# Performance work log

Measured on AMD Instinct MI355X. Metric: run time of the kernel, lower is better.

## Reference

```python
"""Two-layer hybrid decoder trunk with parallel head groups (Hymba-style) and adaLN conditioning.

Each layer is one mixer sub-layer with sandwich RMSNorm and adaLN shift/scale/gate from c:
  h   = RMSNorm_pre(x) * (1 + scale(c)) + shift(c)
  u   = h @ W_in                    (one combined projection, columns split among all head groups)
  y   = concat[FoX(8 heads), RWKV-7(4 heads), MultiPool(4 groups)] * SiLU(gate cols)
  x   = x + gate(c) * RMSNorm_post(y @ W_out)
All mixers are causal (position t reads positions <= t).

Inputs:  x (BATCH, SEQ, D_MODEL) float32, c (BATCH, D_MODEL) float32, per-layer weights stacked on a
         leading DEPTH axis.
Output:  (BATCH, SEQ, D_MODEL)
"""
import jax, jax.numpy as jnp
from jax import lax
import numpy as np

D_MODEL = 1024
BATCH = 8
SEQ = 4096
DEPTH = 2

HEAD_DIM = 64
FOX_HEADS = 8
FOX_W = FOX_HEADS * HEAD_DIM
RWKV_HEADS = 4
RWKV_W = RWKV_HEADS * HEAD_DIM
POOL_GROUPS = 4
POOL_GROUP_DIM = 64
POOL_W = POOL_GROUPS * POOL_GROUP_DIM
POOL_WINDOWS = (2, 4, 8, 16)
D_MIX = FOX_W + RWKV_W + POOL_W
RWKV_DECAY_RANK = 64
RWKV_ICL_RANK = 64
RWKV_SHIFT_W = 3 * RWKV_W + RWKV_DECAY_RANK + RWKV_ICL_RANK
Q_BLOCK = 128
NORM_EPS = 1e-6
RWKV_GN_EPS = 64e-5
DECAY_SCALE = float(np.exp(-0.5))
IN_SPLITS = (FOX_W, FOX_W, FOX_W, FOX_HEADS, RWKV_SHIFT_W, POOL_W, D_MIX)
D_IN = int(sum(IN_SPLITS))
IN_IDX = [int(i) for i in np.cumsum(IN_SPLITS)[:-1]]
RWKV_IDX = [int(i) for i in np.cumsum((RWKV_W, RWKV_W, RWKV_W, RWKV_DECAY_RANK))]


def rms_norm(z, g):
    zf = z.astype(jnp.float32)
    y = zf * lax.rsqrt(jnp.mean(zf * zf, axis=-1, keepdims=True) + NORM_EPS)
    return (y * g.astype(jnp.float32)).astype(z.dtype)


def token_shift(z):
    return jnp.pad(z, ((0, 0), (1, 0), (0, 0)))[:, :-1]


def fox_attention(q, k, v, f_logit, q_gain, k_gain, f_bias):
    """Forgetting attention: softmax(q k^T / sqrt(d) + cum[t] - cum[s]) over s <= t, 128-query blocks."""
    B, S, _ = q.shape

    def heads(z):
        return z.reshape(B, S, FOX_HEADS, HEAD_DIM).transpose(0, 2, 1, 3)

    qh = rms_norm(heads(q), q_gain).astype(jnp.float32) * (HEAD_DIM ** -0.5)
    kh = rms_norm(heads(k), k_gain).astype(jnp.float32)
    vh = heads(v).astype(jnp.float32)
    log_f = jax.nn.log_sigmoid((f_logit + f_bias).astype(jnp.float32))
    cum = jnp.cumsum(log_f, axis=1).transpose(0, 2, 1)
    outs = []
    for i in range(S // Q_BLOCK):
        q0 = i * Q_BLOCK
        L = q0 + Q_BLOCK
        s = jnp.einsum('bhqd,bhkd->bhqk', qh[:, :, q0:L], kh[:, :, :L])
        s = s + cum[:, :, q0:L, None] - cum[:, :, None, :L]
        causal = jnp.arange(L)[None, :] <= (q0 + jnp.arange(Q_BLOCK))[:, None]
        p = jax.nn.softmax(jnp.where(causal, s, -jnp.inf), axis=-1)
        outs.append(jnp.einsum('bhqk,bhkd->bhqd', p, vh[:, :, :L]))
    o = jnp.concatenate(outs, axis=2)
    return o.transpose(0, 2, 1, 3).reshape(B, S, FOX_W).astype(q.dtype)


def rwkv7_time_mix(z, mu, w0, w2, a0, a2, k_k, k_a, r_k, ln_g, ln_b):
    """RWKV-7 time mixing on the projected columns z (B,S,RWKV_SHIFT_W).
    State S (per head, N_v x N_k): S_t = S_{t-1} (diag(w_t) - kk^T (a*kk)) + v_t^T k_t ; o_t = S_t r_t."""
    B, S, _ = z.shape
    zf = z.astype(jnp.float32)
    zf = zf + (token_shift(zf) - zf) * mu.astype(jnp.float32)
    r, k, v, wd, ad = jnp.split(zf, RWKV_IDX, axis=-1)
    log_w = -DECAY_SCALE * jax.nn.sigmoid(w0 + jnp.tanh(wd) @ w2)
    a = jax.nn.sigmoid(a0 + ad @ a2)
    kk = (k * k_k).reshape(B, S, RWKV_HEADS, HEAD_DIM)
    kk = kk / jnp.maximum(jnp.linalg.norm(kk, axis=-1, keepdims=True), 1e-12)
    k = k * (1.0 + (a - 1.0) * k_a)

    def hd(t):
        return t.reshape(B, S, RWKV_HEADS, HEAD_DIM)

    rh, kh, vh, ah = hd(r), hd(k), hd(v), hd(a)
    wh = jnp.exp(hd(log_w))
    xs = tuple(t.transpose(1, 0, 2, 3) for t in (rh, wh, kh, vh, kk, ah))

    def step(state, inp):
        r_t, w_t, k_t, v_t, kk_t, a_t = inp
        sa = jnp.einsum('bhij,bhj->bhi', state, -kk_t)
        state = (state * w_t[:, :, None, :]
                 + sa[..., :, None] * (kk_t * a_t)[:, :, None, :]
                 + v_t[..., :, None] * k_t[:, :, None, :])
        return state, jnp.einsum('bhij,bhj->bhi', state, r_t)

    state0 = jnp.zeros((B, RWKV_HEADS, HEAD_DIM, HEAD_DIM), jnp.float32)
    _, o = lax.scan(step, state0, xs)
    o = o.transpose(1, 0, 2, 3)
    mean = jnp.mean(o, axis=-1, keepdims=True)
    var = jnp.mean(jnp.square(o - mean), axis=-1, keepdims=True)
    o = ((o - mean) * lax.rsqrt(var + RWKV_GN_EPS)).reshape(B, S, RWKV_W) * ln_g + ln_b
    bonus = jnp.sum(rh * kh * r_k, axis=-1, keepdims=True) * vh
    return (o + bonus.reshape(B, S, RWKV_W)).astype(z.dtype)


def trailing_mean(z, w):
    """Mean of z over positions max(0, t-w+1)..t via cumulative sums; z (B,S,C)."""
    S = z.shape[1]
    cs = jnp.pad(jnp.cumsum(z, axis=1), ((0, 0), (1, 0), (0, 0)))
    upper = cs[:, 1:]
    lower = jnp.pad(cs, ((0, 0), (w - 1, 0), (0, 0)))[:, :S]
    count = jnp.minimum(jnp.arange(S) + 1, w).astype(jnp.float32)
    return (upper - lower) / count[None, :, None]


def multiscale_pool(p, pool_w, pool_scale):
    """PoolFormer-style causal pooling: group g uses window POOL_WINDOWS[g]; (mean - token), per-group linear, per-channel scale."""
    B, S, _ = p.shape
    pf = p.astype(jnp.float32).reshape(B, S, POOL_GROUPS, POOL_GROUP_DIM)
    pooled = jnp.stack([trailing_mean(pf[:, :, g], w) - pf[:, :, g]
                        for g, w in enumerate(POOL_WINDOWS)], axis=2)
    y = jnp.einsum('bsgc,gcd->bsgd', pooled, pool_w.astype(jnp.float32))
    return (y.reshape(B, S, POOL_W) * pool_scale).astype(p.dtype)


def setup_inputs(seed: int = 0) -> dict:
    key = jax.random.key(seed)
    ks = jax.random.split(key, 24)
    nrm = lambda k, shape: jax.random.normal(k, shape, jnp.float32)
    L, D = DEPTH, D_MODEL
    return {
        "x": nrm(ks[0], (BATCH, SEQ, D)),
        "c": nrm(ks[1], (BATCH, D)),
        "ada_w": nrm(ks[2], (L, D, 3 * D)) * D ** -0.5,
        "ada_b": nrm(ks[3], (L, 3 * D)) * 0.02,
        "norm_pre": 1.0 + 0.05 * nrm(ks[4], (L, D)),
        "norm_post": 1.0 + 0.05 * nrm(ks[5], (L, D)),
        "w_in": nrm(ks[6], (L, D, D_IN)) * D ** -0.5,
        "fox_q_gain": 1.0 + 0.05 * nrm(ks[7], (L, HEAD_DIM)),
        "fox_k_gain": 1.0 + 0.05 * nrm(ks[8], (L, HEAD_DIM)),
        "fox_f_bias": 2.0 + 0.5 * nrm(ks[9], (L, FOX_HEADS)),
        "rwkv_mu": jax.random.uniform(ks[10], (L, RWKV_SHIFT_W), jnp.float32),
        "rwkv_w0": 0.5 * nrm(ks[11], (L, RWKV_W)),
        "rwkv_w2": nrm(ks[12], (L, RWKV_DECAY_RANK, RWKV_W)) * 0.1,
        "rwkv_a0": 0.1 * nrm(ks[13], (L, RWKV_W)),
        "rwkv_a2": nrm(ks[14], (L, RWKV_ICL_RANK, RWKV_W)) * 0.1,
        "rwkv_k_k": 0.85 + 0.05 * nrm(ks[15], (L, RWKV_W)),
        "rwkv_k_a": 1.0 + 0.05 * nrm(ks[16], (L, RWKV_W)),
        "rwkv_r_k": 0.1 * nrm(ks[17], (L, RWKV_HEADS, HEAD_DIM)),
        "rwkv_ln_g": 1.0 + 0.05 * nrm(ks[18], (L, RWKV_W)),
        "rwkv_ln_b": 0.02 * nrm(ks[19], (L, RWKV_W)),
        "pool_w": nrm(ks[20], (L, POOL_GROUPS, POOL_GROUP_DIM, POOL_GROUP_DIM)) * POOL_GROUP_DIM ** -0.5,
        "pool_scale": 1.0 + 0.1 * nrm(ks[21], (L, POOL_W)),
        "w_out": nrm(ks[22], (L, D_MIX, D)) * D_MIX ** -0.5,
    }


def reference(x, c, ada_w, ada_b, norm_pre, norm_post, w_in, fox_q_gain, fox_k_gain, fox_f_bias,
              rwkv_mu, rwkv_w0, rwkv_w2, rwkv_a0, rwkv_a2, rwkv_k_k, rwkv_k_a, rwkv_r_k,
              rwkv_ln_g, rwkv_ln_b, pool_w, pool_scale, w_out):
    for l in range(DEPTH):
        mod = jax.nn.silu(c) @ ada_w[l] + ada_b[l]
        shift, scale, gate = jnp.split(mod[:, None, :], 3, axis=-1)
        h = rms_norm(x, norm_pre[l]) * (1.0 + scale) + shift
        u = h @ w_in[l]
        q, k, v, f_logit, z_rwkv, p_pool, g = jnp.split(u, IN_IDX, axis=-1)
        y_fox = fox_attention(q, k, v, f_logit, fox_q_gain[l], fox_k_gain[l], fox_f_bias[l])
        y_rwkv = rwkv7_time_mix(z_rwkv, rwkv_mu[l], rwkv_w0[l], rwkv_w2[l], rwkv_a0[l], rwkv_a2[l],
                                rwkv_k_k[l], rwkv_k_a[l], rwkv_r_k[l], rwkv_ln_g[l], rwkv_ln_b[l])
        y_pool = multiscale_pool(p_pool, pool_w[l], pool_scale[l])
        y = jnp.concatenate([y_fox, y_rwkv, y_pool], axis=-1) * jax.nn.silu(g)
        x = x + gate * rms_norm(y @ w_out[l], norm_post[l])
    return x
```

## Files before the change

kernel.hip:

```cpp
#include <hip/hip_runtime.h>
#include <hip/hip_bf16.h>
#include <cstdio>
#include <cstdint>

constexpr int NB = 8, SEQ = 4096, DM = 1024, MTOK = NB * SEQ, NL = 2;
constexpr int D_IN = 3720, NU = 3840;
constexpr int UQ = 0, UK = 512, UV = 1024, UR = 1536  , UP = 2432  , UG = 2688  , UF = 3712  ;
constexpr int SQ = 0, SF = 1536, SR = 1544, SP = 2440, SG = 2696;
constexpr float C2 = 0.125f * 1.4426950408889634f;
constexpr float LOG2E = 1.4426950408889634f;
constexpr float DECAY_SCALE = 0.6065306597126334f;

typedef unsigned short bf16_t;
typedef short bf16x8 __attribute__((ext_vector_type(8)));
typedef float f32x4 __attribute__((ext_vector_type(4)));
typedef unsigned u32x4 __attribute__((ext_vector_type(4)));
typedef unsigned u32x2 __attribute__((ext_vector_type(2)));

__device__ __forceinline__ unsigned f2bf(float f) { unsigned u = __builtin_bit_cast(unsigned, f); return (u + 0x7fffu + ((u >> 16) & 1u)) >> 16; }
__device__ __forceinline__ unsigned pk2(float lo, float hi) { return f2bf(lo) | (f2bf(hi) << 16); }
__device__ __forceinline__ float bf2f(unsigned short b) { return __builtin_bit_cast(float, (unsigned)b << 16); }
__device__ __forceinline__ float bflo(unsigned w) { return __builtin_bit_cast(float, w << 16); }
__device__ __forceinline__ float bfhi(unsigned w) { return __builtin_bit_cast(float, w & 0xffff0000u); }
__device__ __forceinline__ float sigmoidf_(float x) { return 1.f / (1.f + __expf(-x)); }
// ... 109 lines not shown
typedef short bf16x8 __attribute__((ext_vector_type(8)));
typedef float f32x4 __attribute__((ext_vector_type(4)));
typedef unsigned u32x4 __attribute__((ext_vector_type(4)));
constexpr int BM = 256, BK = 64, HALF = 128, HTB = HALF * BK * 2  , STAGE_BYTES = 8 * HTB, NXCD = 8, WGM = 8;

__host__ __device__ __forceinline__ int lds_byte(int r, int c) { const int st = (r >> 4) * 2 + (c >> 5), rr = r & 15, cc = c & 31, ob = rr * 64 + cc * 2; return st * 1024 + (ob ^ (((ob >> 9) & 1) << 5)); }
__host__ __device__ __forceinline__ void stage_rc(int b, int& R, int& C) { const int st = b / 1024, sb = b % 1024, swz = sb ^ (((sb >> 9) & 1) << 5); R = (st >> 1) * 16 + swz / 64; C = (st & 1) * 32 + (swz % 64) / 2; }
__host__ __device__ __forceinline__ int perm32(int rho) { const int n = rho >> 4, i = rho & 15; return 8 * (i >> 2) + 4 * n + (i & 3); }

struct Unit { int pm, pn; };
struct Gemm { const bf16_t* A; const bf16_t* Bt; int M, N, K; };

struct StaticOrder {
    int nM, nN, nwg, G, c;
    __host__ __device__ void init(int M, int N, int G_, int c_) { nM = M / BM; nN = N / BM; nwg = nM * nN; G = G_; c = c_; }
    __host__ __device__ bool next(int i, Unit& u) const {
        const long L = (long)i * G + c; if (L >= nwg) return false;
        int wgid = (int)L; { const int q = nwg / NXCD, r = nwg % NXCD, xcd = wgid % NXCD, off = wgid / NXCD; wgid = (xcd < r ? xcd * (q + 1) : r * (q + 1) + (xcd - r) * q) + off; }
        const int nig = WGM * nN, gid = wgid / nig, fm = gid * WGM, gsz = (nM - fm) < WGM ? (nM - fm) : WGM;
        u.pm = fm + ((wgid % nig) % gsz); u.pn = (wgid % nig) / gsz; return true;
    }
    __device__ __forceinline__ void a_ready(const Unit&) const {}
    __device__ __forceinline__ void done(const Unit&) const {}
};

__device__ __forceinline__ unsigned cvt_pk_bf16(float lo, float hi) { unsigned r; asm volatile("v_cvt_pk_bf16_f32 %0, %1, %2" : "=v"(r) : "v"(lo), "v"(hi)); return r; }

struct EpiU {
    static constexpr bool PERM = true, AFTER_DRAIN = false;
    bf16_t* U; const float* qg; const float* kg; int ldc;
    __device__ __forceinline__ void operator()(const f32x4 (&acc)[2][2][4][2], const Unit& u, int wr, int wc, int fr, int fq) const {
        const int row0 = u.pm * BM + wr * 64 + fr;
        if (u.pn < 4) {
            const float* gp = (u.pn < 2 ? qg : kg) + 8 * fq; const float mult = u.pn < 2 ? (0.125f * 1.4426950408889634f) : 1.f;
            f32x4 gv[2][2];
#pragma unroll
            for (int bj = 0; bj < 2; ++bj)
#pragma unroll
                for (int n = 0; n < 2; ++n) gv[bj][n] = *(const f32x4*)(gp + 32 * bj + 4 * n);
            const int col0 = u.pn * BM + 64 * wc + 8 * fq;
#pragma unroll
            for (int ai = 0; ai < 2; ++ai)
#pragma unroll
                for (int m = 0; m < 4; ++m) {
                    float s = 0.f;
#pragma unroll
                    for (int bj = 0; bj < 2; ++bj)
#pragma unroll
                        for (int n = 0; n < 2; ++n) { const f32x4 x = acc[ai][bj][m][n]; s += (x[0] * x[0] + x[1] * x[1]) + (x[2] * x[2] + x[3] * x[3]); }
                    s += __shfl_xor(s, 16); s += __shfl_xor(s, 32);
                    const float sc = rsqrtf(s * (1.f / 64.f) + 1e-6f) * mult;
                    bf16_t* rowp = U + (size_t)(row0 + ai * HALF + m * 16) * ldc + col0;
#pragma unroll
                    for (int bj = 0; bj < 2; ++bj) { const f32x4 v0 = acc[ai][bj][m][0] * sc * gv[bj][0], v1 = acc[ai][bj][m][1] * sc * gv[bj][1];
                        u32x4 w; w.x = cvt_pk_bf16(v0[0], v0[1]); w.y = cvt_pk_bf16(v0[2], v0[3]); w.z = cvt_pk_bf16(v1[0], v1[1]); w.w = cvt_pk_bf16(v1[2], v1[3]);
                        *(u32x4*)(rowp + bj * 32) = w; }
                }
        } else {
            const int col0 = u.pn * BM + wc * 32 + 8 * fq;
#pragma unroll
            for (int ai = 0; ai < 2; ++ai)
#pragma unroll
                for (int m = 0; m < 4; ++m) { bf16_t* rowp = U + (size_t)(row0 + ai * HALF + m * 16) * ldc + col0;
#pragma unroll
                    for (int bj = 0; bj < 2; ++bj) { const f32x4 v0 = acc[ai][bj][m][0], v1 = acc[ai][bj][m][1];
                        u32x4 w; w.x = cvt_pk_bf16(v0[0], v0[1]); w.y = cvt_pk_bf16(v0[2], v0[3]); w.z = cvt_pk_bf16(v1[0], v1[1]); w.w = cvt_pk_bf16(v1[2], v1[3]);
                        *(u32x4*)(rowp + bj * HALF) = w; } }
        }
    }
};
struct EpiB16 {
    static constexpr bool PERM = true, AFTER_DRAIN = false;
    bf16_t* C; int ldc;
    __device__ __forceinline__ void operator()(const f32x4 (&acc)[2][2][4][2], const Unit& u, int wr, int wc, int fr, int fq) const {
        const int row0 = u.pm * BM + wr * 64 + fr, col0 = u.pn * BM + wc * 32 + 8 * fq;
#pragma unroll
        for (int ai = 0; ai < 2; ++ai)
#pragma unroll
            for (int m = 0; m < 4; ++m) { bf16_t* rowp = C + (size_t)(row0 + ai * HALF + m * 16) * ldc + col0;
#pragma unroll
                for (int bj = 0; bj < 2; ++bj) { const f32x4 v0 = acc[ai][bj][m][0], v1 = acc[ai][bj][m][1];
                    u32x4 w; w.x = cvt_pk_bf16(v0[0], v0[1]); w.y = cvt_pk_bf16(v0[2], v0[3]); w.z = cvt_pk_bf16(v1[0], v1[1]); w.w = cvt_pk_bf16(v1[2], v1[3]);
                    *(u32x4*)(rowp + bj * HALF) = w; } }
    }
};
struct EpiF32 {
    static constexpr bool PERM = false, AFTER_DRAIN = false;
    float* C; int ldc;
    __device__ __forceinline__ void operator()(const f32x4 (&acc)[2][2][4][2], const Unit& u, int wr, int wc, int fr, int fq) const {
        const int row0 = u.pm * BM + wr * 64 + fr, col0 = u.pn * BM + wc * 32 + 4 * fq;
#pragma unroll
        for (int ai = 0; ai < 2; ++ai)
#pragma unroll
            for (int m = 0; m < 4; ++m) { float* rowp = C + (size_t)(row0 + ai * HALF + m * 16) * ldc + col0;
#pragma unroll
                for (int bj = 0; bj < 2; ++bj)
#pragma unroll
                    for (int n = 0; n < 2; ++n) *(f32x4*)(rowp + bj * HALF + n * 16) = acc[ai][bj][m][n]; }
    }
};

template <class Epi, class Sched, bool ALIGN_EPI = false, bool SP2 = false>
__device__ __forceinline__ void gemm_phase(PG8_LAS unsigned char* lds, const Gemm g, const Sched& S, const Epi& E) {
    int tid_ = threadIdx.x; asm volatile("" : "+v"(tid_));
    const int tid = tid_, wid = __builtin_amdgcn_readfirstlane(tid >> 6), lane = tid & 63, wr = wid >> 2, wc = wid & 3, fr = lane & 15, fq = lane >> 4;
    const int K = g.K, nt = K / BK;
    unsigned voffA[2], voffB[2];
#pragma unroll
    for (int i = 0; i < 2; ++i) { int R, C; stage_rc(tid * 16 + i * 8192, R, C); const int Rb = Epi::PERM ? ((R & ~31) + perm32(R & 31)) : R;
        voffA[i] = (unsigned)(R * K + C) * 2u; voffB[i] = (unsigned)(Rb * K + C) * 2u; }
    const size_t kstep = (size_t)(BK * 2);
    const size_t hstep = (size_t)HALF * K * 2;
    const size_t tstep = 2 * hstep;
    const unsigned ldsw = (unsigned)wid * 1024u;
    const int aoff = lds_byte(wr * 64 + fr, fq * 8), boff = lds_byte(wc * 32 + fr, fq * 8);
#define PG8_SA(b, h) (((b) * 2 + (h)) * HTB)
#define PG8_SB(b, h) ((4 + (b) * 2 + (h)) * HTB)
#define PG8_STAGE(bufoff, gbase, voff) do { _Pragma("unroll") for (int _i = 0; _i < 2; ++_i) \
        __builtin_amdgcn_global_load_lds((const unsigned*)((const char*)(gbase) + (voff)[_i]), (PG8_LAS unsigned*)(lds + (bufoff) + ldsw + _i * 8192), 16, 0, 0); } while (0)
#define PG8_LDA(dst, b, h) do { _Pragma("unroll") for (int m = 0; m < 4; ++m) _Pragma("unroll") for (int k = 0; k < 2; ++k) dst[m][k] = *(const PG8_LAS bf16x8*)(lds + PG8_SA(b, h) + aoff + m * 2048 + k * 1024); } while (0)
#define PG8_LDB(dst, b, h) do { _Pragma("unroll") for (int n = 0; n < 2; ++n) _Pragma("unroll") for (int k = 0; k < 2; ++k) dst[n][k] = *(const PG8_LAS bf16x8*)(lds + PG8_SB(b, h) + boff + n * 2048 + k * 1024); } while (0)
#define PG8_MMA(ai, bj, At, Bt) do { __builtin_amdgcn_s_setprio(1); _Pragma("unroll") for (int m = 0; m < 4; ++m) _Pragma("unroll") for (int n = 0; n < 2; ++n) _Pragma("unroll") for (int k = 0; k < 2; ++k) \
        acc[ai][bj][m][n] = __builtin_amdgcn_mfma_f32_16x16x32_bf16(Bt[n][k], At[m][k], acc[ai][bj][m][n], 0, 0, 0); __builtin_amdgcn_s_setprio(0); } while (0)
#define PG8_WAIT_V(n) asm volatile("s_waitcnt vmcnt(" #n ")" ::: "memory")
#define PG8_WAIT_L(n) asm volatile("s_waitcnt lgkmcnt(" #n ")" ::: "memory")
#define PG8_BAR __builtin_amdgcn_s_barrier()
#define PG8_SCHED __builtin_amdgcn_sched_barrier(0)
    Unit cur, nxt; int ui = 0;
    if (!S.next(0, cur)) return;
    f32x4 acc[2][2][4][2];
#pragma unroll
    for (int a = 0; a < 2; ++a)
#pragma unroll
        for (int b = 0; b < 2; ++b)
#pragma unroll
            for (int m = 0; m < 4; ++m)
#pragma unroll
                for (int n = 0; n < 2; ++n) acc[a][b][m][n] = (f32x4){0.f, 0.f, 0.f, 0.f};
    bf16x8 At[4][2], B0[2][2], B1[2][2];
    const char* cA = (const char*)g.A + (size_t)cur.pm * tstep; const char* cB = (const char*)g.Bt + (size_t)cur.pn * tstep;
    S.a_ready(cur);
    if constexpr (SP2) {
        PG8_STAGE(PG8_SB(0, 0), cB, voffB); PG8_STAGE(PG8_SB(0, 1), cB + hstep, voffB); PG8_STAGE(PG8_SA(0, 0), cA, voffA); PG8_STAGE(PG8_SA(0, 1), cA + hstep, voffA);
        if (wr == 1) PG8_BAR;
        PG8_WAIT_V(2); PG8_BAR;
        PG8_STAGE(PG8_SB(1, 0), cB + kstep, voffB); PG8_STAGE(PG8_SA(1, 0), cA + kstep, voffA); PG8_STAGE(PG8_SB(1, 1), cB + hstep + kstep, voffB);
        PG8_WAIT_V(6); PG8_BAR;
    } else {
        PG8_STAGE(PG8_SB(0, 0), cB, voffB); PG8_STAGE(PG8_SA(0, 0), cA, voffA); PG8_STAGE(PG8_SB(0, 1), cB + hstep, voffB); PG8_STAGE(PG8_SA(0, 1), cA + hstep, voffA);
        if (wr == 1) PG8_BAR;
        PG8_WAIT_V(4); PG8_BAR;
        PG8_STAGE(PG8_SB(1, 0), cB + kstep, voffB); PG8_STAGE(PG8_SA(1, 0), cA + kstep, voffA); PG8_STAGE(PG8_SB(1, 1), cB + hstep + kstep, voffB);
        PG8_WAIT_V(6); PG8_BAR;
    }
    for (;;) {
        const bool has_next = S.next(ui + 1, nxt);
        const char* nA = has_next ? (const char*)g.A + (size_t)nxt.pm * tstep : cA; const char* nB = has_next ? (const char*)g.Bt + (size_t)nxt.pn * tstep : cB;
        for (int t = 0; t < nt; t += 2) {
            const bool last = (t == nt - 2);
            const char* a1 = cA + (size_t)(t + 1) * kstep;
            const char* a2 = last ? nA : cA + (size_t)(t + 2) * kstep; const char* b2 = last ? nB : cB + (size_t)(t + 2) * kstep;
            const char* a3 = a2 + kstep; const char* b3 = b2 + kstep;
            if (last && has_next) S.a_ready(nxt);
            if constexpr (SP2) {
            PG8_LDB(B0, 0, 0); PG8_LDB(B1, 0, 1); PG8_SCHED; PG8_LDA(At, 0, 0); PG8_STAGE(PG8_SA(1, 1), a1 + hstep, voffA);
            PG8_WAIT_V(8); PG8_WAIT_L(0); PG8_BAR; PG8_MMA(0, 0, At, B0); PG8_MMA(0, 1, At, B1); PG8_BAR; PG8_SCHED;
            PG8_LDA(At, 0, 1); PG8_STAGE(PG8_SB(0, 0), b2, voffB); PG8_STAGE(PG8_SB(0, 1), b2 + hstep, voffB); PG8_STAGE(PG8_SA(0, 0), a2, voffA);
            PG8_WAIT_V(8); PG8_WAIT_L(0); PG8_BAR; PG8_MMA(1, 0, At, B0); PG8_MMA(1, 1, At, B1); PG8_BAR; PG8_SCHED;
            PG8_LDB(B0, 1, 0); PG8_LDB(B1, 1, 1); PG8_SCHED; PG8_LDA(At, 1, 0); PG8_STAGE(PG8_SA(0, 1), a2 + hstep, voffA);
            PG8_WAIT_V(8); PG8_WAIT_L(0); PG8_BAR; PG8_MMA(0, 0, At, B0); PG8_MMA(0, 1, At, B1); PG8_BAR; PG8_SCHED;
            PG8_LDA(At, 1, 1); PG8_STAGE(PG8_SB(1, 0), b3, voffB); PG8_STAGE(PG8_SB(1, 1), b3 + hstep, voffB); PG8_STAGE(PG8_SA(1, 0), a3, voffA);
            PG8_WAIT_V(8); PG8_WAIT_L(0); PG8_BAR; PG8_MMA(1, 0, At, B0); PG8_MMA(1, 1, At, B1); PG8_BAR; PG8_SCHED;
            } else {
            PG8_LDB(B0, 0, 0); PG8_SCHED; PG8_LDA(At, 0, 0); PG8_STAGE(PG8_SA(1, 1), a1 + hstep, voffA);
            PG8_WAIT_L(8); PG8_BAR; PG8_WAIT_L(0); PG8_MMA(0, 0, At, B0); PG8_BAR; PG8_SCHED;
            PG8_LDB(B1, 0, 1); PG8_STAGE(PG8_SB(0, 0), b2, voffB);
            PG8_BAR; PG8_WAIT_L(0); PG8_MMA(0, 1, At, B1); PG8_BAR;
            PG8_LDA(At, 0, 1); PG8_STAGE(PG8_SA(0, 0), a2, voffA);
            PG8_BAR; PG8_WAIT_L(0); PG8_MMA(1, 0, At, B0); PG8_BAR; PG8_SCHED;
            PG8_STAGE(PG8_SB(0, 1), b2 + hstep, voffB);
            PG8_WAIT_V(6); PG8_BAR; PG8_MMA(1, 1, At, B1); PG8_BAR;
// ... 358 lines not shown
    const int kg = tid >> 6, cl = tid & 63;
    for (int it = blockIdx.x; it < NL * 48; it += gridDim.x) {
        const int l = it / 48, n = (it % 48) * 64 + cl;
        const float* W = p.ada_w + (size_t)l * DM * 3072 + n;
        float acc[NB];
#pragma unroll
        for (int b = 0; b < NB; ++b) acc[b] = 0.f;
#pragma unroll 8
        for (int k = kg * 128; k < kg * 128 + 128; ++k) {
            const float w = W[(size_t)k * 3072];
#pragma unroll
            for (int b = 0; b < NB; ++b) acc[b] += sc[b][k] * w;
        }
#pragma unroll
        for (int b = 0; b < NB; ++b) red[kg][b][cl] = acc[b];
        __syncthreads();
        {
            const int b = tid >> 6;
            float s = p.ada_b[l * 3072 + n];
#pragma unroll
            for (int g = 0; g < 8; ++g) s += red[g][b][cl];
            mod[((size_t)l * NB + b) * 3072 + n] = s;
        }
        __syncthreads();
    }
}

__device__ __forceinline__ void row_h_store(const f32x4 (&v)[4], float rinv, const float* npre, const float* mod_lb, bf16_t* xnrow, int lane) {
#pragma unroll
    for (int j = 0; j < 4; ++j) {
        const int c = j * 256 + lane * 4;
        const f32x4 g = *(const f32x4*)(npre + c), sh = *(const f32x4*)(mod_lb + c), scl = *(const f32x4*)(mod_lb + 1024 + c);
        f32x4 h;
#pragma unroll
        for (int i = 0; i < 4; ++i) h[i] = v[j][i] * rinv * g[i] * (1.f + scl[i]) + sh[i];
        u32x2 w; w.x = pk2(h[0], h[1]); w.y = pk2(h[2], h[3]);
        *(u32x2*)(xnrow + c) = w;
    }
}
__device__ __forceinline__ void phase_rows(const Params& p, int mode, int l) {
    const int tid = otid(), lane = tid & 63, wv = tid >> 6;
    const int gw = blockIdx.x * 8 + wv, ngw = gridDim.x * 8;
    const float* mod = (const float*)(p.ws + WS_MOD);
    bf16_t* XN = (bf16_t*)(p.ws + WS_XN);
    const bf16_t* Z = (const bf16_t*)(p.ws + WS_Z);
    for (int m = gw; m < MTOK; m += ngw) {
        const int b = m / SEQ;
        f32x4 v[4];
        if (mode == 0) {
#pragma unroll
            for (int j = 0; j < 4; ++j) v[j] = *(const f32x4*)(p.x + (size_t)m * DM + j * 256 + lane * 4);
            float s = 0.f;
#pragma unroll
            for (int j = 0; j < 4; ++j) s += v[j][0] * v[j][0] + v[j][1] * v[j][1] + v[j][2] * v[j][2] + v[j][3] * v[j][3];
            const float rinv = rsqrtf(wave_sum(s) * (1.f / DM) + 1e-6f);
            row_h_store(v, rinv, p.norm_pre, mod + ((size_t)0 * NB + b) * 3072, XN + (size_t)m * DM, lane);
        } else {
            f32x4 z[4];
#pragma unroll
            for (int j = 0; j < 4; ++j) { const u32x2 zw = *(const u32x2*)(Z + (size_t)m * DM + j * 256 + lane * 4); z[j] = (f32x4){bflo(zw.x), bfhi(zw.x), bflo(zw.y), bfhi(zw.y)}; }
            float s = 0.f;
#pragma unroll
            for (int j = 0; j < 4; ++j) s += z[j][0] * z[j][0] + z[j][1] * z[j][1] + z[j][2] * z[j][2] + z[j][3] * z[j][3];
            const float rz = rsqrtf(wave_sum(s) * (1.f / DM) + 1e-6f);
            const float* xold = (l == 0) ? p.x : p.out;
            const float* mod_lb = mod + ((size_t)l * NB + b) * 3072;
            float s2 = 0.f;
#pragma unroll
            for (int j = 0; j < 4; ++j) {
                const int c = j * 256 + lane * 4;
                const f32x4 xo = *(const f32x4*)(xold + (size_t)m * DM + c), gp = *(const f32x4*)(p.norm_post + l * DM + c), gt = *(const f32x4*)(mod_lb + 2048 + c);
#pragma unroll
                for (int i = 0; i < 4; ++i) { v[j][i] = xo[i] + gt[i] * (z[j][i] * rz * gp[i]); s2 += v[j][i] * v[j][i]; }
                *(f32x4*)(p.out + (size_t)m * DM + c) = v[j];
            }
            if (l + 1 < NL) {
                const float rinv = rsqrtf(wave_sum(s2) * (1.f / DM) + 1e-6f);
                row_h_store(v, rinv, p.norm_pre + (l + 1) * DM, mod + ((size_t)(l + 1) * NB + b) * 3072, XN + (size_t)m * DM, lane);
            }
        }
    }
}

template <int MODE>
__device__ __forceinline__ void phase_gemm_simple(unsigned char* lds, const bf16_t* A, const bf16_t* Bt, void* Cout, int M, int N, int K, const float* qg, const float* kg) {
    bf16_t (*As)[40] = (bf16_t (*)[40])lds;
    bf16_t (*Bs)[40] = (bf16_t (*)[40])(lds + 128 * 40 * 2);
    const int tid = otid(), lane = tid & 63, wv = tid >> 6;
    const int ntn = N / 64, ntm = M / 128;
    for (int it = blockIdx.x; it < ntm * ntn; it += gridDim.x) {
        const int tm = it / ntn, tn = it % ntn, m0 = tm * 128, n0 = tn * 64;
        f32x4 acc[4];
#pragma unroll
        for (int n = 0; n < 4; ++n) acc[n] = (f32x4){0.f, 0.f, 0.f, 0.f};
        for (int k0 = 0; k0 < K; k0 += 32) {
            {
                const int r = tid >> 2, ch = tid & 3;
                *(u32x4*)(&As[r][ch * 8]) = *(const u32x4*)(A + (size_t)(m0 + r) * K + k0 + ch * 8);
                if (tid < 256) *(u32x4*)(&Bs[r][ch * 8]) = *(const u32x4*)(Bt + (size_t)(n0 + r) * K + k0 + ch * 8);
            }
            __syncthreads();
            const bf16x8 a = *(const bf16x8*)(&As[wv * 16 + (lane & 15)][(lane >> 4) * 8]);
#pragma unroll
            for (int n = 0; n < 4; ++n) {
                const bf16x8 b = *(const bf16x8*)(&Bs[n * 16 + (lane & 15)][(lane >> 4) * 8]);
                acc[n] = __builtin_amdgcn_mfma_f32_16x16x32_bf16(a, b, acc[n], 0, 0, 0);
            }
            __syncthreads();
        }
        if (MODE == 0) {
            bf16_t* C = (bf16_t*)Cout;
            float scale[4] = {1.f, 1.f, 1.f, 1.f};
            float gain[4] = {1.f, 1.f, 1.f, 1.f};
            if (n0 < 1024) {
#pragma unroll
                for (int r = 0; r < 4; ++r) {
                    float s = acc[0][r] * acc[0][r] + acc[1][r] * acc[1][r] + acc[2][r] * acc[2][r] + acc[3][r] * acc[3][r];
                    s += __shfl_xor(s, 1); s += __shfl_xor(s, 2); s += __shfl_xor(s, 4); s += __shfl_xor(s, 8);
                    scale[r] = rsqrtf(s * (1.f / 64.f) + 1e-6f) * (n0 < 512 ? C2 : 1.f);
                }
#pragma unroll
                for (int n = 0; n < 4; ++n) gain[n] = (n0 < 512 ? qg : kg)[n * 16 + (lane & 15)];
            }
#pragma unroll
            for (int n = 0; n < 4; ++n)
#pragma unroll
                for (int r = 0; r < 4; ++r)
                    C[(size_t)(m0 + wv * 16 + (lane >> 4) * 4 + r) * N + n0 + n * 16 + (lane & 15)] = (bf16_t)f2bf(acc[n][r] * scale[r] * gain[n]);
        } else {
            float* C = (float*)Cout;
#pragma unroll
            for (int n = 0; n < 4; ++n)
#pragma unroll
                for (int r = 0; r < 4; ++r) C[(size_t)(m0 + wv * 16 + (lane >> 4) * 4 + r) * N + n0 + n * 16 + (lane & 15)] = acc[n][r];
        }
    }
}

__device__ __forceinline__ void phase_cum(const Params& p, int l, unsigned char* lds) {
    float (*wtot)[8] = (float (*)[8])lds;
    const int tid = otid(), lane = tid & 63, wv = tid >> 6;
    const bf16_t* U = (const bf16_t*)(p.ws + WS_U);
    float* CB = (float*)(p.ws + WS_CB);
    for (int b = blockIdx.x; b < NB; b += gridDim.x) {
        float pre[8][8];
        float run[8];
#pragma unroll
        for (int h = 0; h < 8; ++h) run[h] = 0.f;
#pragma unroll
        for (int i = 0; i < 8; ++i) {
            const u32x4 w = *(const u32x4*)(U + (size_t)(b * SEQ + tid * 8 + i) * NU + UF);
            float f[8] = {bflo(w.x), bfhi(w.x), bflo(w.y), bfhi(w.y), bflo(w.z), bfhi(w.z), bflo(w.w), bfhi(w.w)};
#pragma unroll
            for (int h = 0; h < 8; ++h) {
                const float xx = f[h] + p.f_bias[l * 8 + h];
                const float ls = fminf(xx, 0.f) - __logf(1.f + __expf(-fabsf(xx)));
                run[h] += -ls * LOG2E;
                pre[i][h] = run[h];
            }
        }
        float exc[8];
#pragma unroll
        for (int h = 0; h < 8; ++h) {
            float v = run[h];
#pragma unroll
            for (int o = 1; o < 64; o <<= 1) { const float t = __shfl_up(v, o); if (lane >= o) v += t; }
            if (lane == 63) wtot[wv][h] = v;
            exc[h] = v - run[h];
        }
        __syncthreads();
#pragma unroll
        for (int h = 0; h < 8; ++h) { float base = 0.f; for (int w2 = 0; w2 < wv; ++w2) base += wtot[w2][h]; exc[h] += base; }
#pragma unroll
        for (int h = 0; h < 8; ++h)
#pragma unroll
            for (int i = 0; i < 8; ++i) CB[((size_t)b * 8 + h) * SEQ + tid * 8 + i] = exc[h] + pre[i][h];
        float* cbe = (float*)(lds + 256);
        float* cbq0 = cbe + 512;
#pragma unroll
        for (int h = 0; h < 8; ++h) { if ((tid & 7) == 7) cbe[h * 64 + (tid >> 3)] = exc[h] + pre[7][h]; if ((tid & 31) == 0) cbq0[h * 16 + (tid >> 5)] = exc[h] + pre[0][h]; }
        __syncthreads();
        {
            float gq = fabsf(p.q_gain[l * 64 + lane]), gk = fabsf(p.k_gain[l * 64 + lane]);
#pragma unroll
            for (int o = 1; o < 64; o <<= 1) { gq = fmaxf(gq, __shfl_xor(gq, o)); gk = fmaxf(gk, __shfl_xor(gk, o)); }
            const float dskip = 2.f * 1.02f * (64.f * C2) * gq * gk + 52.f;
            int* TS = (int*)(p.ws + WS_TS);
            for (int it = wv; it < 8 * 16; it += 8) {
                const int h = it >> 4, qb = it & 15, nt = 4 * qb + 4;
                const bool pr = (lane < nt) && (cbe[h * 64 + lane] < cbq0[h * 16 + qb] - dskip);
                int ts = __popcll(__ballot(pr));
                ts &= ~1; ts = ts < nt - 4 ? ts : nt - 4;
                if (lane == 0) TS[(b * 8 + h) * 16 + qb] = ts;
            }
        }
        __syncthreads();
    }
}

typedef _Float16 h8 __attribute__((ext_vector_type(8)));
typedef _Float16 h4 __attribute__((ext_vector_type(4)));
typedef float f32x2 __attribute__((ext_vector_type(2)));
template <int CTRL> __device__ __forceinline__ float dpp_add(float x) {
    const int y = __builtin_amdgcn_update_dpp(0, __builtin_bit_cast(int, x), CTRL, 0xF, 0xF, true);
    return x + __builtin_bit_cast(float, y);
}
__device__ __forceinline__ float row16_sum(float x) {
    x = dpp_add<0xB1>(x); x = dpp_add<0x4E>(x); x = dpp_add<0x141>(x); x = dpp_add<0x140>(x); return x;
}
__device__ __forceinline__ float wave_sum_fast(float x) {
    x = row16_sum(x);
    { const unsigned xi = __builtin_bit_cast(unsigned, x); auto rr = __builtin_amdgcn_permlane16_swap(xi, xi, false, false); const unsigned r0 = rr[0], r1 = rr[1]; x = __builtin_bit_cast(float, r0) + __builtin_bit_cast(float, r1); }
    { const unsigned xi = __builtin_bit_cast(unsigned, x); auto rr = __builtin_amdgcn_permlane32_swap(xi, xi, false, false); const unsigned r0 = rr[0], r1 = rr[1]; x = __builtin_bit_cast(float, r0) + __builtin_bit_cast(float, r1); }
    return x;
}
__device__ __forceinline__ f32x4 mma_nt16(f32x4 acc, const LAS unsigned char* A, int pa, const LAS unsigned char* Bt, int pb, int K, int lane) {
    const LAS unsigned char* ap = A + (lane & 15) * pa + (lane >> 4) * 16;
    const LAS unsigned char* bp = Bt + (lane & 15) * pb + (lane >> 4) * 16;
#pragma unroll
    for (int k = 0; k < K; k += 32) {
        const bf16x8 a = *(const LAS bf16x8*)(ap + 2 * k), b = *(const LAS bf16x8*)(bp + 2 * k);
// ... 135 lines not shown
                }
            }
        }
        __syncthreads();
        {
            const int tr = wv >> 2, ic = wv & 3;
            f32x4 acc = {0.f, 0.f, 0.f, 0.f};
            acc = mma_nt16(acc, L_ + CK_AAK + 16 * tr * P40, P40, L_ + CK_VT + 16 * ic * P40, P40, 32, lane);
#pragma unroll
            for (int r = 0; r < 4; ++r) *(LAS float*)(L_ + CK_RHS + (16 * tr + 4 * fq + r) * PRHS + (64 + 16 * ic + fr) * 4) = acc[r];
        }
        __syncthreads();
        {
            const int col = tid >> 2, pq = tid & 3;
            float acc[8];
#pragma unroll
            for (int i = 0; i < 8; ++i) acc[i] = *(const LAS float*)(L_ + CK_RHS + (4 * i + pq) * PRHS + col * 4);
            const LAS unsigned char* lp = L_ + CK_LF + pq * 32;
#pragma unroll
            for (int s_ = 0; s_ < 31; ++s_) {
                const f32x4 l0 = *(const LAS f32x4*)(lp + s_ * PLF), l1 = *(const LAS f32x4*)(lp + s_ * PLF + 16);
                const int xi_ = __builtin_bit_cast(int, acc[s_ >> 2]); int src;
                switch (s_ & 3) { case 0: src = __builtin_amdgcn_update_dpp(0, xi_, 0x00, 0xF, 0xF, true); break; case 1: src = __builtin_amdgcn_update_dpp(0, xi_, 0x55, 0xF, 0xF, true); break;
                                  case 2: src = __builtin_amdgcn_update_dpp(0, xi_, 0xAA, 0xF, 0xF, true); break; default: src = __builtin_amdgcn_update_dpp(0, xi_, 0xFF, 0xF, 0xF, true); break; }
                const float ws = __builtin_bit_cast(float, src);
#pragma unroll
                for (int i = 0; i < 4; ++i) { acc[i] -= l0[i] * ws; acc[4 + i] -= l1[i] * ws; }
                if ((s_ & 7) == 7) asm volatile("" ::: "memory");
            }
            LAS unsigned char* dst = L_ + (col < 64 ? CK_W1T : CK_W2N) + (col & 63) * P40;
#pragma unroll
            for (int i = 0; i < 8; ++i) *(LAS bf16_t*)(dst + (4 * i + pq) * 2) = cvt1(-acc[i]);
        }
        __syncthreads();
        {
            {
                const int tr = wv >> 2, cc = wv & 3;
                f32x4 acc;
#pragma unroll
                for (int r = 0; r < 4; ++r) acc[r] = bf2f(*(const LAS bf16_t*)(L_ + CK_RT + (16 * tr + 4 * fq + r) * P72 + (16 * cc + fr) * 2));
                acc = mma_nt16(acc, L_ + CK_AQB + 16 * tr * P40, P40, L_ + CK_W1T + 16 * cc * P40, P40, 32, lane);
#pragma unroll
                for (int r = 0; r < 4; ++r) { const int t_ = 16 * tr + 4 * fq + r, j_ = 16 * cc + fr; *(LAS bf16_t*)(L_ + CK_OUT + t_ * 128 + ((((j_ >> 3) ^ (t_ & 7)) << 4) | ((j_ & 7) << 1))) = cvt1(acc[r]); }
                f32x4 ac2 = {0.f, 0.f, 0.f, 0.f};
                ac2 = mma_nt16(ac2, L_ + CK_AQK + 16 * tr * P40, P40, L_ + CK_VT + 16 * cc * P40, P40, 32, lane);
                ac2 = mma_nt16(ac2, L_ + CK_AQB + 16 * tr * P40, P40, L_ + CK_W2N + 16 * cc * P40, P40, 32, lane);
                *(LAS u32x2*)(L_ + CK_OUT + 4096 + (tr * 4 + cc) * 512 + lane * 8) = (u32x2){cvtpk(ac2[0], ac2[1]), cvtpk(ac2[2], ac2[3])};
            }
#pragma unroll
            for (int i = 0; i < 2; ++i) {
                const int tl = 2 * wv + i, rr = tl >> 2, cc = tl & 3;
                f32x4 acc = {0.f, 0.f, 0.f, 0.f};
                acc = mma_nt16(acc, L_ + CK_BBT + 16 * rr * P40, P40, L_ + CK_W1T + 16 * cc * P40, P40, 32, lane);
#pragma unroll
                for (int r = 0; r < 4; ++r) { const int jp = 16 * rr + 4 * fq + r, j = 16 * cc + fr;
                    const float x = acc[r] + ((jp == j) ? *(const LAS float*)(L_ + CK_EGL + j * 4) : 0.f);
                    *(LAS bf16_t*)(L_ + CK_OUT + 8192 + jp * 128 + ((((j >> 3) ^ (jp & 7)) << 4) | ((j & 7) << 1))) = cvt1(x); }
                f32x4 ac2 = {0.f, 0.f, 0.f, 0.f};
                ac2 = mma_nt16(ac2, L_ + CK_VT + 16 * rr * P40, P40, L_ + CK_KBT + 16 * cc * P40, P40, 32, lane);
                ac2 = mma_nt16(ac2, L_ + CK_W2N + 16 * rr * P40, P40, L_ + CK_BBT + 16 * cc * P40, P40, 32, lane);
                *(LAS u32x2*)(L_ + CK_OUT + 16384 + tl * 512 + lane * 8) = (u32x2){cvtpk(ac2[0], ac2[1]), cvtpk(ac2[2], ac2[3])};
            }
        }
        __syncthreads();
        {
            unsigned char* dst = CHK + ((size_t)(b * 4 + h) * NCHK + ch) * CHK_B;
#pragma unroll
            for (int i = 0; i < 3; ++i) *(u32x4*)(dst + (i * NTHREADS + tid) * 16) = *(const LAS u32x4*)(L_ + CK_OUT + (i * NTHREADS + tid) * 16);
        }
    }
}

#undef CK_LOAD
__device__ __forceinline__ void glds16g(const void* gsrc, unsigned lds_dst) { unsigned keep;
    asm volatile("s_mov_b32 %0, m0\n\ts_mov_b32 m0, %2\n\ts_nop 0\n\tglobal_load_lds_dwordx4 %1, off\n\ts_mov_b32 m0, %0" : "=&s"(keep) : "v"(gsrc), "s"(lds_dst) : "memory"); }
constexpr int CN_NBUF = 5, CN_RING = 0, CN_SB = CN_NBUF * CHK_B;
__device__ __forceinline__ void phase_rwkv_chain(const Params& p, unsigned char* lds_, int bh) {
    LAS unsigned char* lds = (LAS unsigned char*)lds_;
    const int tid = otid(), lane = tid & 63, wv = __builtin_amdgcn_readfirstlane(tid >> 6);
    const int fr = lane & 15, fq = lane >> 4, b = bh >> 2, h = bh & 3;
    const unsigned char* rec = p.ws + WS_CHK + (size_t)bh * NCHK * CHK_B;
    float* O32 = (float*)(p.ws + WS_O32);
    const unsigned lds0 = (unsigned)(size_t)lds;
#define CN_DMA(cc) do { const unsigned char* g = rec + (size_t)(cc) * CHK_B + tid * 16; const unsigned d = (unsigned)__builtin_amdgcn_readfirstlane((int)(lds0 + CN_RING + ((cc) % CN_NBUF) * CHK_B + wv * 1024)); \
        glds16g(g, d); glds16g(g + 8192, d + 8192); glds16g(g + 16384, d + 16384); } while (0)
    for (int e = tid; e < 2 * 64 * 72 / 2; e += NTHREADS) *(LAS unsigned*)(lds + CN_SB + e * 4) = 0u;
    CN_DMA(0); CN_DMA(1); CN_DMA(2); CN_DMA(3);
    asm volatile("s_waitcnt vmcnt(0) lgkmcnt(0)\n\ts_barrier" ::: "memory");
#pragma unroll 1
    for (int cc = 0; cc < NCHK; ++cc) {
        int lz_ = 0; asm volatile("" : "+v"(lz_)); LAS unsigned char* L_ = lds + lz_;
        const LAS unsigned char* R = L_ + CN_RING + (cc % CN_NBUF) * CHK_B;
        const LAS unsigned char* Sc = L_ + CN_SB + (cc & 1) * (64 * P72);
        LAS unsigned char* Sn = L_ + CN_SB + ((cc + 1) & 1) * (64 * P72);
        {
            f32x4 acc[2];
#pragma unroll
            for (int i = 0; i < 2; ++i) { const u32x2 nm = *(const LAS u32x2*)(R + 16384 + (2 * wv + i) * 512 + lane * 8); acc[i] = (f32x4){bflo(nm.x), bfhi(nm.x), bflo(nm.y), bfhi(nm.y)}; }
#pragma unroll
            for (int i = 0; i < 2; ++i) { const int tl = 2 * wv + i, ir = tl >> 2, jc = tl & 3;
                acc[i] = mma_nt16s<false, true>(acc[i], Sc + 16 * ir * P72, P72, R + 8192 + 16 * jc * 128, 128, 64, lane); }
#pragma unroll
            for (int i = 0; i < 2; ++i) { const int tl = 2 * wv + i, ir = tl >> 2, jc = tl & 3;
#pragma unroll
                for (int r = 0; r < 4; ++r) *(LAS bf16_t*)(Sn + (16 * ir + 4 * fq + r) * P72 + (16 * jc + fr) * 2) = cvt1(acc[i][r]); }
        }
        {
            const int tr = wv >> 2, ic = wv & 3;
            const u32x2 oh = *(const LAS u32x2*)(R + 4096 + wv * 512 + lane * 8);
            f32x4 acc = {bflo(oh.x), bfhi(oh.x), bflo(oh.y), bfhi(oh.y)};
            acc = mma_nt16s<true, false>(acc, R + 16 * tr * 128, 128, Sc + 16 * ic * P72, P72, 64, lane);
            float* op = O32 + ((size_t)b * SEQ + cc * 32 + 16 * tr + 4 * fq) * 256 + h * 64 + 16 * ic + fr;
#pragma unroll
            for (int r = 0; r < 4; ++r) op[(size_t)r * 256] = acc[r];
        }
        if (cc + 4 < NCHK) CN_DMA(cc + 4);
        if (cc + 4 < NCHK) asm volatile("s_waitcnt vmcnt(9) lgkmcnt(0)\n\ts_barrier" ::: "memory");
        else asm volatile("s_waitcnt vmcnt(0) lgkmcnt(0)\n\ts_barrier" ::: "memory");
    }
#undef CN_DMA
}

__device__ __forceinline__ void phase_rwkv_fin(const Params& p, int l) {
    const int tid = otid(), lane = tid & 63, wv = tid >> 6;
    const bf16_t* U = (const bf16_t*)(p.ws + WS_U);
    const float* O32 = (const float*)(p.ws + WS_O32); const float* BON = (const float*)(p.ws + WS_BON);
    bf16_t* Y = (bf16_t*)(p.ws + WS_Y);
    const int ngw = gridDim.x * 8;
    for (int m2 = blockIdx.x * 8 + wv; m2 < MTOK / 2; m2 += ngw) {
        float o[8], vc[8], vp[8], g[8], bn[8];
#pragma unroll
        for (int k = 0; k < 8; ++k) {
            const int m = 2 * m2 + (k >> 2), h = k & 3, c = h * 64 + lane;
            const bool has_prev = (m % SEQ) != 0;
            o[k] = O32[(size_t)m * 256 + c];
            vc[k] = bf2f(U[(size_t)m * NU + UR + 512 + c]);
            vp[k] = has_prev ? bf2f(U[(size_t)(m - 1) * NU + UR + 512 + c]) : 0.f;
            g[k] = bf2f(U[(size_t)m * NU + UG + 512 + c]);
            bn[k] = BON[(size_t)m * 4 + h];
        }
#pragma unroll
        for (int k = 0; k < 8; ++k) {
            const int m = 2 * m2 + (k >> 2), h = k & 3, c = h * 64 + lane;
            const float mean = wave_sum_fast(o[k]) * (1.f / 64.f);
            const float dv = o[k] - mean;
            const float var = wave_sum_fast(dv * dv) * (1.f / 64.f);
            const float v = vc[k] + (vp[k] - vc[k]) * p.mu[l * 896 + 512 + c];
            const float on = dv * rsqrtf(var + 64e-5f) * p.ln_g[l * 256 + c] + p.ln_b[l * 256 + c] + bn[k] * v;
            Y[(size_t)m * DM + 512 + c] = (bf16_t)f2bf(on * g[k] * __builtin_amdgcn_rcpf(1.f + __expf(-g[k])));
        }
    }
}

template <int W> __device__ __forceinline__ void pool_item(const bf16_t* up, bf16_t* yp, int t0, float scl) {
    unsigned short xc[16], xp[W - 1], gg[16];
#pragma unroll
    for (int i = 0; i < 16; ++i) { xc[i] = up[(size_t)i * NU]; gg[i] = up[(size_t)i * NU + (UG + 768 - UP)]; }
#pragma unroll
    for (int d = 1; d < W; ++d) xp[d - 1] = (t0 - d >= 0) ? up[-(ptrdiff_t)d * NU] : (unsigned short)0;
    float s = 0.f;
#pragma unroll
    for (int d = 1; d < W; ++d) s += bf2f(xp[d - 1]);
#pragma unroll
    for (int i = 0; i < 16; ++i) {
        const int t = t0 + i;
        const float cur = bf2f(xc[i]);
        s += cur;
        const int cnt = (t + 1 < W) ? t + 1 : W;
        const float yv = (s * __builtin_amdgcn_rcpf((float)cnt) - cur) * scl;
        const float gv = bf2f(gg[i]);
        yp[(size_t)i * DM] = (bf16_t)f2bf(yv * gv * __builtin_amdgcn_rcpf(1.f + __expf(-gv)));
        const int k = i - W + 1;
        s -= (k >= 0) ? bf2f(xc[k >= 0 ? k : 0]) : bf2f(xp[k < 0 ? -k - 1 : 0]);
    }
}
__device__ __forceinline__ void phase_pool(const Params& p, int l) {
    const bf16_t* U = (const bf16_t*)(p.ws + WS_U);
    bf16_t* Y = (bf16_t*)(p.ws + WS_Y);
    const int tid = otid(), c = tid & 255, sub = tid >> 8, g = __builtin_amdgcn_readfirstlane(c >> 6);
    const float scl = p.pool_scale[l * 256 + c];
    for (int it = blockIdx.x * 2 + sub; it < MTOK / 16; it += gridDim.x * 2) {
        const int m0 = it * 16, t0 = m0 % SEQ;
        const bf16_t* up = U + (size_t)m0 * NU + UP + c;
        bf16_t* yp = Y + (size_t)m0 * DM + 768 + c;
        if (g == 0) pool_item<2>(up, yp, t0, scl); else if (g == 1) pool_item<4>(up, yp, t0, scl); else if (g == 2) pool_item<8>(up, yp, t0, scl); else pool_item<16>(up, yp, t0, scl);
    }
}

__global__ void __launch_bounds__(NTHREADS, 2) mega_fwd(Params p) {
    extern __shared__ __attribute__((aligned(16))) unsigned char lds[];
    volatile LAS unsigned* MISC = (volatile LAS unsigned*)((LAS unsigned char*)lds + MISC_OFF);
    if (threadIdx.x < 32) MISC[threadIdx.x] = 0u;
    __syncthreads();
    XcdBarrier bar = xcd_barrier_post((unsigned*)(p.ws + WS_CTL) + CW_BAR, MISC + 8);
#define GRID_BAR() do { XcdBarrier b_ = bar; unsigned* bp_ = (unsigned*)(p.ws + WS_CTL) + CW_BAR; asm volatile("" : "+s"(bp_)); b_.bar = bp_; xcd_barrier(b_); } while (0)
    bf16_t* XN = (bf16_t*)(p.ws + WS_XN); bf16_t* Y = (bf16_t*)(p.ws + WS_Y); bf16_t* U = (bf16_t*)(p.ws + WS_U); bf16_t* Z = (bf16_t*)(p.ws + WS_Z);

    phase_weights(p, lds);
    phase_mod(p, lds);
    GRID_BAR();
    phase_rows(p, 0, 0);
// ... 58 lines not shown
```

Before: 1.614 ms.

## Specialize RWKV chunk-chain waves into state-update and output-producer roles

```diff
diff --git a/kernel.hip b/kernel.hip
--- a/kernel.hip
+++ b/kernel.hip
@@ -215,21 +215,6 @@
                 for (int bj = 0; bj < 2; ++bj) { const f32x4 v0 = acc[ai][bj][m][0], v1 = acc[ai][bj][m][1];
                     u32x4 w; w.x = cvt_pk_bf16(v0[0], v0[1]); w.y = cvt_pk_bf16(v0[2], v0[3]); w.z = cvt_pk_bf16(v1[0], v1[1]); w.w = cvt_pk_bf16(v1[2], v1[3]);
                     *(u32x4*)(rowp + bj * HALF) = w; } }
-    }
-};
-struct EpiF32 {
-    static constexpr bool PERM = false, AFTER_DRAIN = false;
-    float* C; int ldc;
-    __device__ __forceinline__ void operator()(const f32x4 (&acc)[2][2][4][2], const Unit& u, int wr, int wc, int fr, int fq) const {
-        const int row0 = u.pm * BM + wr * 64 + fr, col0 = u.pn * BM + wc * 32 + 4 * fq;
-#pragma unroll
-        for (int ai = 0; ai < 2; ++ai)
-#pragma unroll
-            for (int m = 0; m < 4; ++m) { float* rowp = C + (size_t)(row0 + ai * HALF + m * 16) * ldc + col0;
-#pragma unroll
-                for (int bj = 0; bj < 2; ++bj)
-#pragma unroll
-                    for (int n = 0; n < 2; ++n) *(f32x4*)(rowp + bj * HALF + n * 16) = acc[ai][bj][m][n]; }
     }
 };
 
@@ -754,61 +739,6 @@
     }
 }
 
-template <int MODE>
-__device__ __forceinline__ void phase_gemm_simple(unsigned char* lds, const bf16_t* A, const bf16_t* Bt, void* Cout, int M, int N, int K, const float* qg, const float* kg) {
-    bf16_t (*As)[40] = (bf16_t (*)[40])lds;
-    bf16_t (*Bs)[40] = (bf16_t (*)[40])(lds + 128 * 40 * 2);
-    const int tid = otid(), lane = tid & 63, wv = tid >> 6;
-    const int ntn = N / 64, ntm = M / 128;
-    for (int it = blockIdx.x; it < ntm * ntn; it += gridDim.x) {
-        const int tm = it / ntn, tn = it % ntn, m0 = tm * 128, n0 = tn * 64;
-        f32x4 acc[4];
-#pragma unroll
-        for (int n = 0; n < 4; ++n) acc[n] = (f32x4){0.f, 0.f, 0.f, 0.f};
-        for (int k0 = 0; k0 < K; k0 += 32) {
-            {
-                const int r = tid >> 2, ch = tid & 3;
-                *(u32x4*)(&As[r][ch * 8]) = *(const u32x4*)(A + (size_t)(m0 + r) * K + k0 + ch * 8);
-                if (tid < 256) *(u32x4*)(&Bs[r][ch * 8]) = *(const u32x4*)(Bt + (size_t)(n0 + r) * K + k0 + ch * 8);
-            }
-            __syncthreads();
-            const bf16x8 a = *(const bf16x8*)(&As[wv * 16 + (lane & 15)][(lane >> 4) * 8]);
-#pragma unroll
-            for (int n = 0; n < 4; ++n) {
-                const bf16x8 b = *(const bf16x8*)(&Bs[n * 16 + (lane & 15)][(lane >> 4) * 8]);
-                acc[n] = __builtin_amdgcn_mfma_f32_16x16x32_bf16(a, b, acc[n], 0, 0, 0);
-            }
-            __syncthreads();
-        }
-        if (MODE == 0) {
-            bf16_t* C = (bf16_t*)Cout;
-            float scale[4] = {1.f, 1.f, 1.f, 1.f};
-            float gain[4] = {1.f, 1.f, 1.f, 1.f};
-            if (n0 < 1024) {
-#pragma unroll
-                for (int r = 0; r < 4; ++r) {
-                    float s = acc[0][r] * acc[0][r] + acc[1][r] * acc[1][r] + acc[2][r] * acc[2][r] + acc[3][r] * acc[3][r];
-                    s += __shfl_xor(s, 1); s += __shfl_xor(s, 2); s += __shfl_xor(s, 4); s += __shfl_xor(s, 8);
-                    scale[r] = rsqrtf(s * (1.f / 64.f) + 1e-6f) * (n0 < 512 ? C2 : 1.f);
-                }
-#pragma unroll
-                for (int n = 0; n < 4; ++n) gain[n] = (n0 < 512 ? qg : kg)[n * 16 + (lane & 15)];
-            }
-#pragma unroll
-            for (int n = 0; n < 4; ++n)
-#pragma unroll
-                for (int r = 0; r < 4; ++r)
-                    C[(size_t)(m0 + wv * 16 + (lane >> 4) * 4 + r) * N + n0 + n * 16 + (lane & 15)] = (bf16_t)f2bf(acc[n][r] * scale[r] * gain[n]);
-        } else {
-            float* C = (float*)Cout;
-#pragma unroll
-            for (int n = 0; n < 4; ++n)
-#pragma unroll
-                for (int r = 0; r < 4; ++r) C[(size_t)(m0 + wv * 16 + (lane >> 4) * 4 + r) * N + n0 + n * 16 + (lane & 15)] = acc[n][r];
-        }
-    }
-}
-
 __device__ __forceinline__ void phase_cum(const Params& p, int l, unsigned char* lds) {
     float (*wtot)[8] = (float (*)[8])lds;
     const int tid = otid(), lane = tid & 63, wv = tid >> 6;
@@ -1110,8 +1040,8 @@
     const unsigned char* rec = p.ws + WS_CHK + (size_t)bh * NCHK * CHK_B;
     float* O32 = (float*)(p.ws + WS_O32);
     const unsigned lds0 = (unsigned)(size_t)lds;
-#define CN_DMA(cc) do { const unsigned char* g = rec + (size_t)(cc) * CHK_B + tid * 16; const unsigned d = (unsigned)__builtin_amdgcn_readfirstlane((int)(lds0 + CN_RING + ((cc) % CN_NBUF) * CHK_B + wv * 1024)); \
-        glds16g(g, d); glds16g(g + 8192, d + 8192); glds16g(g + 16384, d + 16384); } while (0)
+#define CN_DMA(cc) do { if (wv < 4) { const unsigned char* g = rec + (size_t)(cc) * CHK_B + (tid & 255) * 16; const unsigned d = (unsigned)__builtin_amdgcn_readfirstlane((int)(lds0 + CN_RING + ((cc) % CN_NBUF) * CHK_B + wv * 1024)); \
+        glds16g(g, d); glds16g(g + 4096, d + 4096); glds16g(g + 8192, d + 8192); glds16g(g + 12288, d + 12288); glds16g(g + 16384, d + 16384); glds16g(g + 20480, d + 20480); } } while (0)
     for (int e = tid; e < 2 * 64 * 72 / 2; e += NTHREADS) *(LAS unsigned*)(lds + CN_SB + e * 4) = 0u;
     CN_DMA(0); CN_DMA(1); CN_DMA(2); CN_DMA(3);
     asm volatile("s_waitcnt vmcnt(0) lgkmcnt(0)\n\ts_barrier" ::: "memory");
@@ -1121,30 +1051,40 @@
         const LAS unsigned char* R = L_ + CN_RING + (cc % CN_NBUF) * CHK_B;
         const LAS unsigned char* Sc = L_ + CN_SB + (cc & 1) * (64 * P72);
         LAS unsigned char* Sn = L_ + CN_SB + ((cc + 1) & 1) * (64 * P72);
-        {
-            f32x4 acc[2];
-#pragma unroll
-            for (int i = 0; i < 2; ++i) { const u32x2 nm = *(const LAS u32x2*)(R + 16384 + (2 * wv + i) * 512 + lane * 8); acc[i] = (f32x4){bflo(nm.x), bfhi(nm.x), bflo(nm.y), bfhi(nm.y)}; }
-#pragma unroll
-            for (int i = 0; i < 2; ++i) { const int tl = 2 * wv + i, ir = tl >> 2, jc = tl & 3;
-                acc[i] = mma_nt16s<false, true>(acc[i], Sc + 16 * ir * P72, P72, R + 8192 + 16 * jc * 128, 128, 64, lane); }
-#pragma unroll
-            for (int i = 0; i < 2; ++i) { const int tl = 2 * wv + i, ir = tl >> 2, jc = tl & 3;
-#pragma unroll
-                for (int r = 0; r < 4; ++r) *(LAS bf16_t*)(Sn + (16 * ir + 4 * fq + r) * P72 + (16 * jc + fr) * 2) = cvt1(acc[i][r]); }
-        }
-        {
-            const int tr = wv >> 2, ic = wv & 3;
-            const u32x2 oh = *(const LAS u32x2*)(R + 4096 + wv * 512 + lane * 8);
-            f32x4 acc = {bflo(oh.x), bfhi(oh.x), bflo(oh.y), bfhi(oh.y)};
-            acc = mma_nt16s<true, false>(acc, R + 16 * tr * 128, 128, Sc + 16 * ic * P72, P72, 64, lane);
-            float* op = O32 + ((size_t)b * SEQ + cc * 32 + 16 * tr + 4 * fq) * 256 + h * 64 + 16 * ic + fr;
-#pragma unroll
-            for (int r = 0; r < 4; ++r) op[(size_t)r * 256] = acc[r];
-        }
-        if (cc + 4 < NCHK) CN_DMA(cc + 4);
-        if (cc + 4 < NCHK) asm volatile("s_waitcnt vmcnt(9) lgkmcnt(0)\n\ts_barrier" ::: "memory");
-        else asm volatile("s_waitcnt vmcnt(0) lgkmcnt(0)\n\ts_barrier" ::: "memory");
+        if (wv < 4) {
+            const int ir = wv;
+            f32x4 acc[4];
+#pragma unroll
+            for (int jc = 0; jc < 4; ++jc) { const u32x2 nm = *(const LAS u32x2*)(R + 16384 + (4 * ir + jc) * 512 + lane * 8); acc[jc] = (f32x4){bflo(nm.x), bfhi(nm.x), bflo(nm.y), bfhi(nm.y)}; }
+            const LAS unsigned char* ap = Sc + (16 * ir + fr) * P72 + fq * 16;
+            const bf16x8 a0 = *(const LAS bf16x8*)(ap), a1 = *(const LAS bf16x8*)(ap + 64);
+#pragma unroll
+            for (int jc = 0; jc < 4; ++jc) {
+                const LAS unsigned char* bp = R + 8192 + (16 * jc + fr) * 128;
+                const bf16x8 b0 = *(const LAS bf16x8*)(bp + ((fq ^ (fr & 7)) << 4)), b1 = *(const LAS bf16x8*)(bp + (((fq + 4) ^ (fr & 7)) << 4));
+                acc[jc] = __builtin_amdgcn_mfma_f32_16x16x32_bf16(a0, b0, acc[jc], 0, 0, 0);
+                acc[jc] = __builtin_amdgcn_mfma_f32_16x16x32_bf16(a1, b1, acc[jc], 0, 0, 0);
+            }
+#pragma unroll
+            for (int jc = 0; jc < 4; ++jc)
+#pragma unroll
+                for (int r = 0; r < 4; ++r) *(LAS bf16_t*)(Sn + (16 * ir + 4 * fq + r) * P72 + (16 * jc + fr) * 2) = cvt1(acc[jc][r]);
+            if (cc + 4 < NCHK) CN_DMA(cc + 4);
+            if (cc + 4 < NCHK) asm volatile("s_waitcnt vmcnt(18) lgkmcnt(0)\n\ts_barrier" ::: "memory");
+            else asm volatile("s_waitcnt vmcnt(0) lgkmcnt(0)\n\ts_barrier" ::: "memory");
+        } else {
+#pragma unroll
+            for (int k = 0; k < 2; ++k) {
+                const int o = 2 * (wv - 4) + k, tr = o >> 2, ic = o & 3;
+                const u32x2 oh = *(const LAS u32x2*)(R + 4096 + o * 512 + lane * 8);
+                f32x4 acc = {bflo(oh.x), bfhi(oh.x), bflo(oh.y), bfhi(oh.y)};
+                acc = mma_nt16s<true, false>(acc, R + 16 * tr * 128, 128, Sc + 16 * ic * P72, P72, 64, lane);
+                float* op = O32 + ((size_t)b * SEQ + cc * 32 + 16 * tr + 4 * fq) * 256 + h * 64 + 16 * ic + fr;
+#pragma unroll
+                for (int r = 0; r < 4; ++r) op[(size_t)r * 256] = acc[r];
+            }
+            asm volatile("s_waitcnt lgkmcnt(0)\n\ts_barrier" ::: "memory");
+        }
     }
 #undef CN_DMA
 }
```

Result: no change. 1.598 ms (-1.0%).
